# Optimization experiments

Measured on AMD Instinct MI355X. Metric: run time of the kernel, lower is better.

Reference implementation:

```python
"""Two-layer chunk-causal hybrid encoder trunk.

Even layers: one combined input projection feeding two parallel head groups,
  (A) chunked gMLP spatial gating (4 groups, 128-position blocks, block-lower-triangular
      chunk mask) and (B) Conformer convolution module (GLU -> causal depthwise conv(31)
      -> LayerNorm -> swish). Outputs are concatenated into one output projection.
Odd layers: S5-style block-diagonal complex state-space layer (groups of 16 channels,
  64-dim complex diagonal state per group, ZOH, associative scan) -> GELU -> GLU output
  projection.
Every layer then cross-attends (4 heads) into the memory tokens and runs a SwiGLU FFN.
Pre-RMSNorm on every sub-layer, plain residual adds, final RMSNorm.

Inputs:  x (BATCH, SEQ, D_MODEL), mem (BATCH, MEM_LEN, D_MODEL), plus parameters.
Output:  (BATCH, SEQ, D_MODEL).
"""
import math
import jax, jax.numpy as jnp
from jax import lax

D_MODEL = 1024
BATCH = 8
SEQ = 4096
DEPTH = 2

CHUNK = 64
MEM_LEN = 256
EPS = 1e-6
A_WIDTH = 512
A_GROUPS = 4
A_GROUP_DIM = A_WIDTH // A_GROUPS
GMLP_BLOCK = 128
B_WIDTH = 512
CONV_WIDTH = 31
MIX_WIDTH = A_WIDTH + B_WIDTH
IN_WIDTH = 2 * A_WIDTH + 2 * B_WIDTH
C_WIDTH = 512
C_GROUP_CH = 16
C_GROUPS = C_WIDTH // C_GROUP_CH
C_STATE = 64
DT_MIN = 1e-3
DT_MAX = 1e-1
CA_HEADS = 4
CA_HEAD_DIM = D_MODEL // CA_HEADS
FFN_HIDDEN = -(-8 * D_MODEL // (3 * 256)) * 256
N_EVEN = (DEPTH + 1) // 2
N_ODD = DEPTH // 2


def rmsnorm(x, g):
    xf = x.astype(jnp.float32)
    y = xf * lax.rsqrt(jnp.mean(xf * xf, axis=-1, keepdims=True) + EPS)
    return (y * g.astype(jnp.float32)).astype(x.dtype)


def layernorm(x, g=None, b=None):
    xf = x.astype(jnp.float32)
    mu = jnp.mean(xf, axis=-1, keepdims=True)
    xc = xf - mu
    y = xc * lax.rsqrt(jnp.mean(xc * xc, axis=-1, keepdims=True) + EPS)
    if g is not None:
        y = y * g.astype(jnp.float32) + b.astype(jnp.float32)
    return y.astype(x.dtype)


def gmlp_spatial_gate(u, v, w_s, b_s):
    bn, s, _ = v.shape
    v = layernorm(v)
    v = v.reshape(bn, s // GMLP_BLOCK, GMLP_BLOCK, A_GROUPS, A_GROUP_DIM)
    chunk_id = jnp.arange(GMLP_BLOCK) // CHUNK
    mask = chunk_id[None, :] <= chunk_id[:, None]
    w = jnp.where(mask[None], w_s, jnp.zeros_like(w_s))
    sg = jnp.einsum('gij,bnjgc->bnigc', w, v) + b_s.T[None, None, :, :, None]
    return u * sg.reshape(bn, s, A_WIDTH)


def conformer_conv(a, g, conv_w, conv_b, ln_g, ln_b):
    h = a * jax.nn.sigmoid(g)
    h = lax.conv_general_dilated(
        h, conv_w[:, None, :].astype(h.dtype), window_strides=(1,),
        padding=[(CONV_WIDTH - 1, 0)], dimension_numbers=('NWC', 'WIO', 'NWC'),
        feature_group_count=B_WIDTH) + conv_b
    h = layernorm(h, ln_g, ln_b)
    return jax.nn.silu(h)


def _complex_affine_combine(e1, e2):
    a1r, a1i, b1r, b1i = e1
    a2r, a2i, b2r, b2i = e2
    ar = a1r * a2r - a1i * a2i
    ai = a1r * a2i + a1i * a2r
    br = a2r * b1r - a2i * b1i + b2r
    bi = a2r * b1i + a2i * b1r + b2i
    return (ar, ai, br, bi)


def s5_layer(u, lam_re, lam_im, log_dt, b_re, b_im, c_re, c_im, d_skip):
    bn, s, _ = u.shape
    f32 = jnp.float32
    uf = u.astype(f32)
    dt = jnp.exp(log_dt.astype(f32))[:, None]
    lr = lam_re.astype(f32)
    li = lam_im.astype(f32)
    mag = jnp.exp(lr * dt)
    ar = mag * jnp.cos(li * dt)
    ai = mag * jnp.sin(li * dt)
    den = lr * lr + li * li
    qr = ((ar - 1.0) * lr + ai * li) / den
    qi = (ai * lr - (ar - 1.0) * li) / den
    br_ = b_re.astype(f32)
    bi_ = b_im.astype(f32)
    bbr = qr[..., None] * br_ - qi[..., None] * bi_
    bbi = qr[..., None] * bi_ + qi[..., None] * br_
    ug = uf.reshape(bn, s, C_GROUPS, C_GROUP_CH).transpose(1, 0, 2, 3)
    bu_r = jnp.einsum('sbgc,gpc->sbgp', ug, bbr)
    bu_i = jnp.einsum('sbgc,gpc->sbgp', ug, bbi)
    a_r = jnp.broadcast_to(ar[None, None], (s, 1, C_GROUPS, C_STATE))
    a_i = jnp.broadcast_to(ai[None, None], (s, 1, C_GROUPS, C_STATE))
    _, _, xr, xi = lax.associative_scan(_complex_affine_combine, (a_r, a_i, bu_r, bu_i), axis=0)
    y = (jnp.einsum('sbgp,gcp->sbgc', xr, c_re.astype(f32))
         - jnp.einsum('sbgp,gcp->sbgc', xi, c_im.astype(f32)))
    y = y.transpose(1, 0, 2, 3).reshape(bn, s, C_WIDTH) + d_skip.astype(f32) * uf
    return y.astype(u.dtype)


def cross_attention(xn, memn, wq, wk, wv, wo):
    bn, s, _ = xn.shape
    m = memn.shape[1]
    q = (xn @ wq).reshape(bn, s, CA_HEADS, CA_HEAD_DIM)
    k = (memn @ wk).reshape(bn, m, CA_HEADS, CA_HEAD_DIM)
    v = (memn @ wv).reshape(bn, m, CA_HEADS, CA_HEAD_DIM)
    sc = jnp.einsum('bshd,bmhd->bhsm', q, k).astype(jnp.float32) * (CA_HEAD_DIM ** -0.5)
    p = jax.nn.softmax(sc, axis=-1).astype(v.dtype)
    o = jnp.einsum('bhsm,bmhd->bshd', p, v).reshape(bn, s, D_MODEL)
    return o @ wo


def swiglu(xn, wg, wu, wd):
    return (jax.nn.silu(xn @ wg) * (xn @ wu)) @ wd


def setup_inputs(seed: int = 0) -> dict:
    key = jax.random.key(seed)
    ks = iter(jax.random.split(key, 48))

    def nrm(shape, scale):
        return jax.random.normal(next(ks), shape, jnp.float32) * scale

    def gain(shape):
        return 1.0 + nrm(shape, 0.02)

    d, h = D_MODEL, FFN_HIDDEN
    inp = {}
    inp['x'] = nrm((BATCH, SEQ, d), 1.0)
    inp['mem'] = nrm((BATCH, MEM_LEN, d), 1.0)
    inp['e_norm'] = gain((N_EVEN, d))
    inp['e_w_in'] = nrm((N_EVEN, d, IN_WIDTH), d ** -0.5)
    inp['e_gmlp_w'] = nrm((N_EVEN, A_GROUPS, GMLP_BLOCK, GMLP_BLOCK), 0.5 * GMLP_BLOCK ** -0.5)
    inp['e_gmlp_b'] = gain((N_EVEN, A_GROUPS, GMLP_BLOCK))
    inp['e_conv_w'] = nrm((N_EVEN, CONV_WIDTH, B_WIDTH), CONV_WIDTH ** -0.5)
    inp['e_conv_b'] = nrm((N_EVEN, B_WIDTH), 0.02)
    inp['e_conv_ln_g'] = gain((N_EVEN, B_WIDTH))
    inp['e_conv_ln_b'] = nrm((N_EVEN, B_WIDTH), 0.02)
    inp['e_w_out'] = nrm((N_EVEN, MIX_WIDTH, d), MIX_WIDTH ** -0.5)
    inp['o_norm'] = gain((N_ODD, d))
    inp['o_w_in'] = nrm((N_ODD, d, C_WIDTH), d ** -0.5)
    inp['o_lam_re'] = -0.5 + nrm((N_ODD, C_GROUPS, C_STATE), 0.01)
    inp['o_lam_im'] = (math.pi * jnp.arange(C_STATE, dtype=jnp.float32))[None, None, :] + nrm((N_ODD, C_GROUPS, C_STATE), 0.01)
    inp['o_log_dt'] = jax.random.uniform(next(ks), (N_ODD, C_GROUPS), jnp.float32, math.log(DT_MIN), math.log(DT_MAX))
    inp['o_b_re'] = nrm((N_ODD, C_GROUPS, C_STATE, C_GROUP_CH), (2 * C_GROUP_CH) ** -0.5)
    inp['o_b_im'] = nrm((N_ODD, C_GROUPS, C_STATE, C_GROUP_CH), (2 * C_GROUP_CH) ** -0.5)
    inp['o_c_re'] = nrm((N_ODD, C_GROUPS, C_GROUP_CH, C_STATE), (2 * C_STATE) ** -0.5)
    inp['o_c_im'] = nrm((N_ODD, C_GROUPS, C_GROUP_CH, C_STATE), (2 * C_STATE) ** -0.5)
    inp['o_d'] = gain((N_ODD, C_WIDTH))
    inp['o_w_out'] = nrm((N_ODD, C_WIDTH, 2 * d), C_WIDTH ** -0.5)
    inp['ca_norm'] = gain((DEPTH, d))
    inp['ca_mem_norm'] = gain((DEPTH, d))
    inp['ca_wq'] = nrm((DEPTH, d, d), d ** -0.5)
    inp['ca_wk'] = nrm((DEPTH, d, d), d ** -0.5)
    inp['ca_wv'] = nrm((DEPTH, d, d), d ** -0.5)
    inp['ca_wo'] = nrm((DEPTH, d, d), d ** -0.5)
    inp['ffn_norm'] = gain((DEPTH, d))
    inp['ffn_w_gate'] = nrm((DEPTH, d, h), d ** -0.5)
    inp['ffn_w_up'] = nrm((DEPTH, d, h), d ** -0.5)
    inp['ffn_w_down'] = nrm((DEPTH, h, d), h ** -0.5)
    inp['final_norm'] = gain((d,))
    return inp


def reference(x, mem, e_norm, e_w_in, e_gmlp_w, e_gmlp_b, e_conv_w, e_conv_b, e_conv_ln_g,
              e_conv_ln_b, e_w_out, o_norm, o_w_in, o_lam_re, o_lam_im, o_log_dt, o_b_re,
              o_b_im, o_c_re, o_c_im, o_d, o_w_out, ca_norm, ca_mem_norm, ca_wq, ca_wk, ca_wv,
              ca_wo, ffn_norm, ffn_w_gate, ffn_w_up, ffn_w_down, final_norm):
    for i in range(DEPTH):
        j = i // 2
        if i % 2 == 0:
            hn = rmsnorm(x, e_norm[j])
            proj = hn @ e_w_in[j]
            a_u, a_v, b_a, b_g = jnp.split(proj, [A_WIDTH, 2 * A_WIDTH, 2 * A_WIDTH + B_WIDTH], axis=-1)
            out_a = gmlp_spatial_gate(jax.nn.gelu(a_u), jax.nn.gelu(a_v), e_gmlp_w[j], e_gmlp_b[j])
            out_b = conformer_conv(b_a, b_g, e_conv_w[j], e_conv_b[j], e_conv_ln_g[j], e_conv_ln_b[j])
            mix = jnp.concatenate([out_a, out_b], axis=-1) @ e_w_out[j]
        else:
            hn = rmsnorm(x, o_norm[j])
            u = hn @ o_w_in[j]
            y = s5_layer(u, o_lam_re[j], o_lam_im[j], o_log_dt[j], o_b_re[j], o_b_im[j],
                         o_c_re[j], o_c_im[j], o_d[j])
            o = jax.nn.gelu(y) @ o_w_out[j]
            mix = o[..., :D_MODEL] * jax.nn.sigmoid(o[..., D_MODEL:])
        x = x + mix
        x = x + cross_attention(rmsnorm(x, ca_norm[i]), rmsnorm(mem, ca_mem_norm[i]),
                                ca_wq[i], ca_wk[i], ca_wv[i], ca_wo[i])
        x = x + swiglu(rmsnorm(x, ffn_norm[i]), ffn_w_gate[i], ffn_w_up[i], ffn_w_down[i])
    return rmsnorm(x, final_norm)
```

## Files before the change

kernel.hip:

```cpp
#include <hip/hip_runtime.h>
#include <hip/hip_cooperative_groups.h>
#include <cstdio>
#include <cstdint>
namespace cg = cooperative_groups;

#ifndef MK_MULTI
#define MK_MULTI 0
#endif
#ifndef MK_ALIGN
#define MK_ALIGN true
#endif
#ifndef BARPROBE
#define BARPROBE 0
#endif
#ifndef MK_CGSYNC
#define MK_CGSYNC 0
#endif

#define LAS __attribute__((address_space(3)))
typedef unsigned short bf16_t;
typedef short bf16x8 __attribute__((ext_vector_type(8)));
typedef float f32x4 __attribute__((ext_vector_type(4)));
typedef float f32x2 __attribute__((ext_vector_type(2)));
typedef unsigned u32x4 __attribute__((ext_vector_type(4)));
typedef unsigned u32x2 __attribute__((ext_vector_type(2)));

constexpr int T = 32768, D = 1024, SEQ = 4096, NB = 8, MT = 2048, FH = 2816;
constexpr float EPS = 1e-6f;
constexpr int SL = 32;
constexpr int NCH = T / SL;
constexpr int AK = SL * 16 + 128;

constexpr size_t MiB = 1u << 20;
constexpr size_t WS_WIN0 = 0, WS_WOUT0 = 4 * MiB, WS_WOIN = 6 * MiB, WS_WOOUT = 7 * MiB, WS_WQ = 9 * MiB, WS_WK = 13 * MiB, WS_WV = 17 * MiB, WS_WO = 21 * MiB;
constexpr size_t WS_WGU = 25 * MiB, WS_WD = 47 * MiB, WS_GW = 58 * MiB, WS_AL = 59 * MiB, WS_BT3 = 60 * MiB, WS_GM = 80 * MiB, WS_MEMN = 88 * MiB, WS_KL = 92 * MiB, WS_VL = 100 * MiB;
constexpr size_t WS_XB = 110 * MiB, WS_QO = 174 * MiB, WS_P = 238 * MiB, WS_R0 = 302 * MiB;
constexpr size_t WS_WQK = WS_P, WS_WVO = WS_P + 32 * MiB;
constexpr size_t WS_HM = WS_R0, WS_U = WS_R0, WS_V = WS_R0 + 32 * MiB, WS_H = WS_R0 + 64 * MiB, WS_MIX = WS_R0 + 96 * MiB;
constexpr size_t WS_ACOMB = WS_R0, WS_XLOC = WS_R0 + 40 * MiB, WS_Y = WS_R0 + 56 * MiB;
constexpr size_t WS_SS = WS_R0 + 176 * MiB, WS_VST = WS_SS + 2 * MiB, WS_BAR = WS_VST + 1 * MiB, WS_END = WS_BAR + 1 * MiB;
constexpr size_t WGU_L = (size_t)2 * FH * D * 2, WD_L = (size_t)D * FH * 2, WSQ_L = (size_t)D * D * 2;

constexpr int RING_BYTES = 131072, XCH_OFF = RING_BYTES, MISC_OFF = RING_BYTES + 8192, LDS_BYTES = 147456;

__device__ __forceinline__ unsigned cvt_pk_bf16(float lo, float hi) { unsigned r; asm volatile("v_cvt_pk_bf16_f32 %0, %1, %2" : "=v"(r) : "v"(lo), "v"(hi)); return r; }
__device__ __forceinline__ float bf2f(unsigned short b) { return __builtin_bit_cast(float, (unsigned)b << 16); }
__device__ __forceinline__ float bflo(unsigned w) { return __builtin_bit_cast(float, w << 16); }
__device__ __forceinline__ float bfhi(unsigned w) { return __builtin_bit_cast(float, w & 0xffff0000u); }
__device__ __forceinline__ float sigmoid_f(float x) { return __builtin_amdgcn_rcpf(1.0f + __expf(-x)); }
__device__ __forceinline__ float silu_f(float x) { return x * sigmoid_f(x); }
__device__ __forceinline__ float gelu_f(float x) { return x * sigmoid_f(1.5957691216f * (x + 0.044715f * x * x * x)); }
typedef unsigned long long u64;
__device__ __forceinline__ void fx_add(u64* p, float q) { atomicAdd(p, (u64)(long long)(q * 16777216.0f)); }
__device__ __forceinline__ float fx_get(const u64* p) { return (float)(long long)(*p) * (1.0f / 16777216.0f); }
__device__ __forceinline__ float wave_sum(float v) {
#pragma unroll
    for (int o = 1; o < 64; o <<= 1) v += __shfl_xor(v, o);
    return v;
}
__device__ __forceinline__ u32x4 pack8(f32x4 a, f32x4 b) { u32x4 w; w.x = cvt_pk_bf16(a[0], a[1]); w.y = cvt_pk_bf16(a[2], a[3]); w.z = cvt_pk_bf16(b[0], b[1]); w.w = cvt_pk_bf16(b[2], b[3]); return w; }

namespace pg8 {
constexpr int BM = 256, BK = 64, HALF = 128, HTB = HALF * BK * 2, NXCD = 8, WGM = 4;
__device__ __forceinline__ int lds_byte(int r, int c) { const int st = (r >> 4) * 2 + (c >> 5), rr = r & 15, cc = c & 31, ob = rr * 64 + cc * 2; return st * 1024 + (ob ^ (((ob >> 9) & 1) << 5)); }
__device__ __forceinline__ void stage_rc(int b, int& R, int& C) { const int st = b / 1024, sb = b % 1024, swz = sb ^ (((sb >> 9) & 1) << 5); R = (st >> 1) * 16 + swz / 64; C = (st & 1) * 32 + (swz % 64) / 2; }
__device__ __forceinline__ int perm32(int rho) { const int n = rho >> 4, i = rho & 15; return 8 * (i >> 2) + 4 * n + (i & 3); }

struct Unit { int pm, pn, z; };
struct Gemm { const bf16_t* A; const bf16_t* Bt; int lda, ldb, K, nz0; long sAz0, sAz1, sBz0, sBz1; };
struct Sched {
    int nM, nN, per, total, G, c;
    __device__ __forceinline__ void init(int nM_, int nN_, int nz, int G_, int c_) { nM = nM_; nN = nN_; per = nM_ * nN_; total = per * nz; G = G_; c = c_; }
    __device__ __forceinline__ bool next(int i, Unit& u) const {
        const long L = (long)i * G + c; if (L >= total) return false;
        const int z = (int)(L / per); int wgid = (int)(L % per);
        { const int q = per / NXCD, r = per % NXCD, xcd = wgid % NXCD, off = wgid / NXCD; wgid = (xcd < r ? xcd * (q + 1) : r * (q + 1) + (xcd - r) * q) + off; }
        const int nig = WGM * nN, gid = wgid / nig, fm = gid * WGM, gsz = (nM - fm) < WGM ? (nM - fm) : WGM;
        u.pm = fm + ((wgid % nig) % gsz); u.pn = (wgid % nig) / gsz; u.z = z; return true;
    }
};

template <bool ALIGN, class Epi>
__device__ __forceinline__ void gemm_phase(LAS unsigned char* lds, const Gemm g, const Sched& S, const Epi& E, const int tid) {
    const int wid = __builtin_amdgcn_readfirstlane(tid >> 6), lane = tid & 63, wr = wid >> 2, wc = wid & 3, fr = lane & 15, fq = lane >> 4;
    const int nt = g.K / BK;
    unsigned voffA[2], voffB[2];
#pragma unroll
    for (int i = 0; i < 2; ++i) { int R, C; stage_rc(tid * 16 + i * 8192, R, C); const int Rb = (R & ~31) + perm32(R & 31);
        voffA[i] = (unsigned)(R * g.lda + C) * 2u; voffB[i] = (unsigned)(Rb * g.ldb + C) * 2u; }
    const size_t kstep = (size_t)(BK * 2);
    const size_t hsA = (size_t)HALF * g.lda * 2, hsB = (size_t)HALF * g.ldb * 2;
    const unsigned ldsw = (unsigned)wid * 1024u;
    const int aoff = lds_byte(wr * 64 + fr, fq * 8), boff = lds_byte(wc * 32 + fr, fq * 8);
#define PG8_SA(b, h) (((b) * 2 + (h)) * HTB)
#define PG8_SB(b, h) ((4 + (b) * 2 + (h)) * HTB)
#define PG8_STAGE(bufoff, gbase, voff) do { _Pragma("unroll") for (int _i = 0; _i < 2; ++_i) \
        __builtin_amdgcn_global_load_lds((const unsigned*)((const char*)(gbase) + (voff)[_i]), (LAS unsigned*)(lds + (bufoff) + ldsw + _i * 8192), 16, 0, 0); } while (0)
#define PG8_LDA(dst, b, h) do { _Pragma("unroll") for (int m = 0; m < 4; ++m) _Pragma("unroll") for (int k = 0; k < 2; ++k) dst[m][k] = *(const LAS bf16x8*)(lds + PG8_SA(b, h) + aoff + m * 2048 + k * 1024); } while (0)
#define PG8_LDB(dst, b, h) do { _Pragma("unroll") for (int n = 0; n < 2; ++n) _Pragma("unroll") for (int k = 0; k < 2; ++k) dst[n][k] = *(const LAS bf16x8*)(lds + PG8_SB(b, h) + boff + n * 2048 + k * 1024); } while (0)
#define PG8_MMA(ai, bj, At, Bt) do { __builtin_amdgcn_s_setprio(1); _Pragma("unroll") for (int m = 0; m < 4; ++m) _Pragma("unroll") for (int n = 0; n < 2; ++n) _Pragma("unroll") for (int k = 0; k < 2; ++k) \
        acc[ai][bj][m][n] = __builtin_amdgcn_mfma_f32_16x16x32_bf16(Bt[n][k], At[m][k], acc[ai][bj][m][n], 0, 0, 0); __builtin_amdgcn_s_setprio(0); } while (0)
#define PG8_WAIT_V(n) asm volatile("s_waitcnt vmcnt(" #n ")" ::: "memory")
#define PG8_WAIT_L(n) asm volatile("s_waitcnt lgkmcnt(" #n ")" ::: "memory")
#define PG8_BAR __builtin_amdgcn_s_barrier()
#define PG8_SCHED __builtin_amdgcn_sched_barrier(0)
#define PG8_UA(u) ((const char*)g.A + 2 * ((size_t)((u).z % g.nz0) * g.sAz0 + (size_t)((u).z / g.nz0) * g.sAz1 + (size_t)(u).pm * BM * g.lda))
#define PG8_UB(u) ((const char*)g.Bt + 2 * ((size_t)((u).z % g.nz0) * g.sBz0 + (size_t)((u).z / g.nz0) * g.sBz1 + (size_t)(u).pn * BM * g.ldb))
    Unit cur, nxt; int ui = 0;
    if (!S.next(0, cur)) return;
    f32x4 acc[2][2][4][2];
#pragma unroll
    for (int a = 0; a < 2; ++a)
#pragma unroll
        for (int b = 0; b < 2; ++b)
#pragma unroll
            for (int m = 0; m < 4; ++m)
#pragma unroll
                for (int n = 0; n < 2; ++n) acc[a][b][m][n] = (f32x4){0.f, 0.f, 0.f, 0.f};
    bf16x8 At[4][2], B0[2][2], B1[2][2];
    const char* cA = PG8_UA(cur); const char* cB = PG8_UB(cur);
    PG8_STAGE(PG8_SB(0, 0), cB, voffB); PG8_STAGE(PG8_SB(0, 1), cB + hsB, voffB); PG8_STAGE(PG8_SA(0, 0), cA, voffA); PG8_STAGE(PG8_SA(0, 1), cA + hsA, voffA);
    if (wr == 1) PG8_BAR;
    PG8_WAIT_V(2); PG8_BAR;
    PG8_STAGE(PG8_SB(1, 0), cB + kstep, voffB); PG8_STAGE(PG8_SA(1, 0), cA + kstep, voffA); PG8_STAGE(PG8_SB(1, 1), cB + hsB + kstep, voffB);
    PG8_WAIT_V(6); PG8_BAR;
    for (;;) {
        const bool has_next = S.next(ui + 1, nxt);
        const char* nA = has_next ? PG8_UA(nxt) : cA; const char* nB = has_next ? PG8_UB(nxt) : cB;
        for (int t = 0; t < nt; t += 2) {
            const bool last = (t == nt - 2);
            const char* a1 = cA + (size_t)(t + 1) * kstep;
            const char* a2 = last ? nA : cA + (size_t)(t + 2) * kstep; const char* b2 = last ? nB : cB + (size_t)(t + 2) * kstep;
            const char* a3 = a2 + kstep; const char* b3 = b2 + kstep;
            PG8_LDB(B0, 0, 0); PG8_LDB(B1, 0, 1); PG8_SCHED; PG8_LDA(At, 0, 0); PG8_STAGE(PG8_SA(1, 1), a1 + hsA, voffA);
            PG8_WAIT_V(8); PG8_WAIT_L(0); PG8_BAR; PG8_MMA(0, 0, At, B0); PG8_MMA(0, 1, At, B1); PG8_BAR; PG8_SCHED;
            PG8_LDA(At, 0, 1); PG8_STAGE(PG8_SB(0, 0), b2, voffB); PG8_STAGE(PG8_SB(0, 1), b2 + hsB, voffB); PG8_STAGE(PG8_SA(0, 0), a2, voffA);
            PG8_WAIT_V(8); PG8_WAIT_L(0); PG8_BAR; PG8_MMA(1, 0, At, B0); PG8_MMA(1, 1, At, B1); PG8_BAR; PG8_SCHED;
            PG8_LDB(B0, 1, 0); PG8_LDB(B1, 1, 1); PG8_SCHED; PG8_LDA(At, 1, 0); PG8_STAGE(PG8_SA(0, 1), a2 + hsA, voffA);
            PG8_WAIT_V(8); PG8_WAIT_L(0); PG8_BAR; PG8_MMA(0, 0, At, B0); PG8_MMA(0, 1, At, B1); PG8_BAR; PG8_SCHED;
            PG8_LDA(At, 1, 1); PG8_STAGE(PG8_SB(1, 0), b3, voffB); PG8_STAGE(PG8_SB(1, 1), b3 + hsB, voffB); PG8_STAGE(PG8_SA(1, 0), a3, voffA);
            PG8_WAIT_V(8); PG8_WAIT_L(0); PG8_BAR; PG8_MMA(1, 0, At, B0); PG8_MMA(1, 1, At, B1); PG8_BAR; PG8_SCHED;
        }
        if (ALIGN) { if (wr == 0) PG8_BAR; }
        E(acc, cur, wr, wc, fr, fq, lds);
        if (!has_next) break;
#pragma unroll
        for (int a = 0; a < 2; ++a)
#pragma unroll
            for (int b = 0; b < 2; ++b)
#pragma unroll
                for (int m = 0; m < 4; ++m)
#pragma unroll
                    for (int n = 0; n < 2; ++n) acc[a][b][m][n] = (f32x4){0.f, 0.f, 0.f, 0.f};
        cur = nxt; cA = nA; cB = nB; ++ui;
        if (ALIGN) { if (wr == 1) PG8_BAR; }
    }
    PG8_WAIT_V(0);
    if (!ALIGN) { if (wr == 0) PG8_BAR; }
    PG8_BAR;
#undef PG8_SA
#undef PG8_SB
#undef PG8_STAGE
#undef PG8_LDA
#undef PG8_LDB
#undef PG8_MMA
#undef PG8_UA
#undef PG8_UB
}

typedef f32x4 Acc[2][2][4][2];
#define EPI_ARGS Acc& acc, const Unit& u, int wr, int wc, int fr, int fq, LAS unsigned char* lds
__device__ __forceinline__ int efence() { asm volatile("" ::: "memory"); return 1; }
#define ROWLOOP _Pragma("unroll") for (int ai = 0; ai < 2; ++ai) _Pragma("unroll") for (int m = 0; m < 4; ++m) for (int once_ = efence(); once_; once_ = 0)

#define LOAD_RS8(rs, ssp, row0) float rs[2][4]; { u64 raw_[2][4]; _Pragma("unroll") for (int ai = 0; ai < 2; ++ai) _Pragma("unroll") for (int m = 0; m < 4; ++m) raw_[ai][m] = (ssp)[(row0) + ai * 128 + m * 16]; \
    _Pragma("unroll") for (int ai = 0; ai < 2; ++ai) _Pragma("unroll") for (int m = 0; m < 4; ++m) rs[ai][m] = rsqrtf((float)(long long)raw_[ai][m] * (1.0f / 16777216.0f) * (1.0f / D) + EPS); }
struct EpiIn0 {
    const u64* ss; bf16_t* U; bf16_t* V; bf16_t* H; u64* vst;
    __device__ __forceinline__ void operator()(EPI_ARGS) const {
        const int row0 = u.pm * 256 + wr * 64 + fr;
        LOAD_RS8(rs8, ss, row0);
        if (u.pn < 4) {
            bf16_t* dst = (u.pn < 2) ? U : V; const int col0 = (u.pn & 1) * 256 + wc * 32 + 8 * fq; const bool st = u.pn >= 2;
            ROWLOOP { const int row = row0 + ai * 128 + m * 16; const float rs = rs8[ai][m]; float s = 0.f, q = 0.f;
#pragma unroll
                for (int bj = 0; bj < 2; ++bj) { f32x4 v0 = acc[ai][bj][m][0] * rs, v1 = acc[ai][bj][m][1] * rs;
#pragma unroll
                    for (int e = 0; e < 4; ++e) { v0[e] = gelu_f(v0[e]); v1[e] = gelu_f(v1[e]); s += v0[e] + v1[e]; q += v0[e] * v0[e] + v1[e] * v1[e]; }
                    *(u32x4*)(dst + (size_t)row * 512 + col0 + bj * 128) = pack8(v0, v1); }
                if (st) { s += __shfl_xor(s, 16); s += __shfl_xor(s, 32); q += __shfl_xor(q, 16); q += __shfl_xor(q, 32);
                    if (fq == 0) { fx_add(vst + 2 * row, s); fx_add(vst + 2 * row + 1, q); } }
            }
        } else {
            const int col0 = (u.pn - 4) * 128 + wc * 32 + 8 * fq;
            ROWLOOP { const int row = row0 + ai * 128 + m * 16; const float rs = rs8[ai][m]; f32x4 h0, h1;
#pragma unroll
                for (int e = 0; e < 4; ++e) { h0[e] = acc[ai][0][m][0][e] * rs * sigmoid_f(acc[ai][1][m][0][e] * rs); h1[e] = acc[ai][0][m][1][e] * rs * sigmoid_f(acc[ai][1][m][1][e] * rs); }
                *(u32x4*)(H + (size_t)row * 512 + col0) = pack8(h0, h1); }
        }
    }
};
__device__ __forceinline__ void unpack8(u32x4 b, f32x4& o0, f32x4& o1) { o0 = (f32x4){bflo(b.x), bfhi(b.x), bflo(b.y), bfhi(b.y)}; o1 = (f32x4){bflo(b.z), bfhi(b.z), bflo(b.w), bfhi(b.w)}; }
template <bool GLU> struct EpiRes {
    bf16_t* xb; u64* ss; int zrows;
    __device__ __forceinline__ void operator()(EPI_ARGS) const {
        const int row0 = u.z * zrows + u.pm * 256 + wr * 64 + fr;
#pragma unroll
        for (int ai = 0; ai < 2; ++ai) {
            u32x4 pre[4][2];
#pragma unroll
            for (int m = 0; m < 4; ++m) { const int row = row0 + ai * 128 + m * 16;
                if (GLU) pre[m][0] = *(const u32x4*)(xb + (size_t)row * D + u.pn * 128 + wc * 32 + 8 * fq);
                else {
#pragma unroll
                    for (int bj = 0; bj < 2; ++bj) pre[m][bj] = *(const u32x4*)(xb + (size_t)row * D + u.pn * 256 + bj * 128 + wc * 32 + 8 * fq); } }
#pragma unroll
            for (int m = 0; m < 4; ++m) for (int once_ = efence(); once_; once_ = 0) { const int row = row0 + ai * 128 + m * 16; float q = 0.f;
                if (GLU) { const size_t off = (size_t)row * D + u.pn * 128 + wc * 32 + 8 * fq;
                    f32x4 o0, o1; unpack8(pre[m][0], o0, o1);
#pragma unroll
                    for (int e = 0; e < 4; ++e) { o0[e] += acc[ai][0][m][0][e] * sigmoid_f(acc[ai][1][m][0][e]); o1[e] += acc[ai][0][m][1][e] * sigmoid_f(acc[ai][1][m][1][e]);
                        q += o0[e] * o0[e] + o1[e] * o1[e]; }
                    *(u32x4*)(xb + off) = pack8(o0, o1);
                } else {
#pragma unroll
                    for (int bj = 0; bj < 2; ++bj) { const size_t off = (size_t)row * D + u.pn * 256 + bj * 128 + wc * 32 + 8 * fq;
                        f32x4 o0, o1; unpack8(pre[m][bj], o0, o1); o0 += acc[ai][bj][m][0]; o1 += acc[ai][bj][m][1];
#pragma unroll
                        for (int e = 0; e < 4; ++e) q += o0[e] * o0[e] + o1[e] * o1[e];
                        *(u32x4*)(xb + off) = pack8(o0, o1); }
                }
                q += __shfl_xor(q, 16); q += __shfl_xor(q, 32);
                if (fq == 0) fx_add(ss + row, q);
            }
        }
    }
};
struct EpiStore {
    bf16_t* O; int ldc, nz0; long sz0, sz1; const u64* ss; float scale;
    __device__ __forceinline__ void operator()(EPI_ARGS) const {
        bf16_t* base = O + (size_t)(u.z % nz0) * sz0 + (size_t)(u.z / nz0) * sz1; const int row0 = u.pm * 256 + wr * 64 + fr, col0 = u.pn * 256 + wc * 32 + 8 * fq;
        float rs8[2][4];
        if (ss) { LOAD_RS8(t8, ss, row0);
#pragma unroll
            for (int ai = 0; ai < 2; ++ai)
#pragma unroll
                for (int m = 0; m < 4; ++m) rs8[ai][m] = t8[ai][m] * scale; }
        else {
#pragma unroll
            for (int ai = 0; ai < 2; ++ai)
#pragma unroll
                for (int m = 0; m < 4; ++m) rs8[ai][m] = scale; }
        ROWLOOP { const int row = row0 + ai * 128 + m * 16; const float rs = rs8[ai][m];
#pragma unroll
            for (int bj = 0; bj < 2; ++bj) *(u32x4*)(base + (size_t)row * ldc + col0 + bj * 128) = pack8(acc[ai][bj][m][0] * rs, acc[ai][bj][m][1] * rs); }
    }
};
struct EpiSoftmax {
    bf16_t* P; const u64* ss;
    __device__ __forceinline__ void operator()(EPI_ARGS) const {
        LAS float* X = (LAS float*)(lds + XCH_OFF); LAS float* Y = X + 1024;
        const int grow0 = u.z * SEQ + u.pm * 256 + wr * 64 + fr;
        LOAD_RS8(rs8, ss, grow0);
        ROWLOOP { const int r = ai * 128 + wr * 64 + m * 16 + fr; const float sc = rs8[ai][m] * 0.0625f; float mx = -3.0e38f;
#pragma unroll
            for (int bj = 0; bj < 2; ++bj)
#pragma unroll
                for (int n = 0; n < 2; ++n) { acc[ai][bj][m][n] = acc[ai][bj][m][n] * sc;
#pragma unroll
                    for (int e = 0; e < 4; ++e) mx = fmaxf(mx, acc[ai][bj][m][n][e]); }
            mx = fmaxf(mx, __shfl_xor(mx, 16)); mx = fmaxf(mx, __shfl_xor(mx, 32));
            if (fq == 0) X[r * 4 + wc] = mx; }
        asm volatile("s_waitcnt lgkmcnt(0)" ::: "memory"); __builtin_amdgcn_s_barrier(); asm volatile("" ::: "memory");
        ROWLOOP { const int r = ai * 128 + wr * 64 + m * 16 + fr; const f32x4 xm = *(const LAS f32x4*)(X + r * 4); const float mx = fmaxf(fmaxf(xm[0], xm[1]), fmaxf(xm[2], xm[3])); float s = 0.f;
#pragma unroll
            for (int bj = 0; bj < 2; ++bj)
#pragma unroll
                for (int n = 0; n < 2; ++n)
#pragma unroll
                    for (int e = 0; e < 4; ++e) { const float p = __expf(acc[ai][bj][m][n][e] - mx); acc[ai][bj][m][n][e] = p; s += p; }
            s += __shfl_xor(s, 16); s += __shfl_xor(s, 32);
            if (fq == 0) Y[r * 4 + wc] = s; }
        asm volatile("s_waitcnt lgkmcnt(0)" ::: "memory"); __builtin_amdgcn_s_barrier(); asm volatile("" ::: "memory");
        ROWLOOP { const int r = ai * 128 + wr * 64 + m * 16 + fr; const f32x4 ys = *(const LAS f32x4*)(Y + r * 4); const float inv = 1.0f / ((ys[0] + ys[1]) + (ys[2] + ys[3]));
#pragma unroll
            for (int bj = 0; bj < 2; ++bj) *(u32x4*)(P + (size_t)(u.z * SEQ + u.pm * 256 + r) * D + u.pn * 256 + bj * 128 + wc * 32 + 8 * fq) = pack8(acc[ai][bj][m][0] * inv, acc[ai][bj][m][1] * inv); }
    }
};
struct EpiFfn1 {
    const u64* ss; bf16_t* HM;
    __device__ __forceinline__ void operator()(EPI_ARGS) const {
        const int row0 = u.pm * 256 + wr * 64 + fr, col0 = u.pn * 128 + wc * 32 + 8 * fq;
        LOAD_RS8(rs8, ss, row0);
        ROWLOOP { const int row = row0 + ai * 128 + m * 16; const float rs = rs8[ai][m]; f32x4 h0, h1;
#pragma unroll
            for (int e = 0; e < 4; ++e) { h0[e] = silu_f(acc[ai][0][m][0][e] * rs) * (acc[ai][1][m][0][e] * rs); h1[e] = silu_f(acc[ai][0][m][1][e] * rs) * (acc[ai][1][m][1][e] * rs); }
            *(u32x4*)(HM + (size_t)row * FH + col0) = pack8(h0, h1); }
    }
};
struct EpiOin {
    const u64* ss; bf16_t* AC;
    __device__ __forceinline__ void operator()(EPI_ARGS) const {
        const int row0 = u.pm * 256 + wr * 64 + fr;
        LOAD_RS8(rs8, ss, row0);
        ROWLOOP { const int row = row0 + ai * 128 + m * 16; const float rs = rs8[ai][m];
#pragma unroll
            for (int bj = 0; bj < 2; ++bj) { const int col = u.pn * 256 + bj * 128 + wc * 32 + 8 * fq;
                *(u32x4*)(AC + (size_t)(col >> 4) * NCH * AK + (size_t)(row / SL) * AK + (row % SL) * 16 + (col & 8)) = pack8(acc[ai][bj][m][0] * rs, acc[ai][bj][m][1] * rs); } }
    }
};
struct EpiS5State {
    float* XL;
    __device__ __forceinline__ void operator()(EPI_ARGS) const {
        const int row0 = u.pm * 256 + wr * 64 + fr, col0 = wc * 32 + 8 * fq;
        ROWLOOP { const int row = row0 + ai * 128 + m * 16; float* p = XL + (size_t)u.z * NCH * 128 + (size_t)row * 128 + col0;
            *(f32x4*)p = acc[ai][0][m][0]; *(f32x4*)(p + 4) = acc[ai][0][m][1]; }
    }
};
struct EpiS5Out {
    const bf16_t* AC; const float* dsk; bf16_t* Y;
    __device__ __forceinline__ void operator()(EPI_ARGS) const {
        const int g = u.z, row0 = u.pm * 256 + wr * 64 + fr;
        f32x4 dv[2][2];
#pragma unroll
        for (int bj = 0; bj < 2; ++bj) { const int ch = g * 16 + ((u.pn * 256 + bj * 128 + wc * 32 + 8 * fq) & 8); dv[bj][0] = *(const f32x4*)(dsk + ch); dv[bj][1] = *(const f32x4*)(dsk + ch + 4); }
#pragma unroll
        for (int ai = 0; ai < 2; ++ai) {
            u32x4 pre[4][2];
#pragma unroll
            for (int m = 0; m < 4; ++m)
#pragma unroll
                for (int bj = 0; bj < 2; ++bj) pre[m][bj] = *(const u32x4*)(AC + (size_t)g * NCH * AK + (size_t)(row0 + ai * 128 + m * 16) * AK + u.pn * 256 + bj * 128 + wc * 32 + 8 * fq);
#pragma unroll
            for (int m = 0; m < 4; ++m) for (int once_ = efence(); once_; once_ = 0) { const int row = row0 + ai * 128 + m * 16;
#pragma unroll
                for (int bj = 0; bj < 2; ++bj) { const int col = u.pn * 256 + bj * 128 + wc * 32 + 8 * fq, k = col >> 4, ch = g * 16 + (col & 8);
                    f32x4 u0, u1; unpack8(pre[m][bj], u0, u1);
                    f32x4 y0 = acc[ai][bj][m][0] + dv[bj][0] * u0, y1 = acc[ai][bj][m][1] + dv[bj][1] * u1;
#pragma unroll
                    for (int e = 0; e < 4; ++e) { y0[e] = gelu_f(y0[e]); y1[e] = gelu_f(y1[e]); }
                    *(u32x4*)(Y + (size_t)(row * SL + k) * 512 + ch) = pack8(y0, y1); } }
        }
    }
};
}

#define XB_TMO      128
#define XB_XCNT(j)  (256  + 64 * (j))
#define XB_XSUB(j)  (1280 + 64 * (j))
#define XB_XGEN(j)  (2304 + 64 * (j))
#define XB_TOP      3328
#define XB_TOPGEN   3392
#define XCD_BAR_WORDS 3456
#define XB_SPIN_CAP (1u << 22)
__device__ __forceinline__ unsigned xb_ld(unsigned* p)              { return __hip_atomic_load(p, __ATOMIC_RELAXED, __HIP_MEMORY_SCOPE_AGENT); }
__device__ __forceinline__ unsigned xb_add(unsigned* p, unsigned v) { return __hip_atomic_fetch_add(p, v, __ATOMIC_RELAXED, __HIP_MEMORY_SCOPE_AGENT); }
__device__ __forceinline__ unsigned xb_xcc_id() { return (unsigned)__builtin_amdgcn_s_getreg((3 << 11) | 20) & 0xFu; }
#define XB_SPIN(cond, bar) do { unsigned _sp = 0; while (cond) { __builtin_amdgcn_s_sleep(1); \
    if ((++_sp & 255u) == 0u) { if (xb_ld(&(bar)[XB_TMO])) break; if (_sp > XB_SPIN_CAP) { atomicAdd(&(bar)[XB_TMO], 1u); break; } } } } while (0)
struct XcdBarrier { unsigned* bar; unsigned x; volatile LAS unsigned* st; };
__device__ __forceinline__ XcdBarrier xcd_barrier_post(unsigned* bar, volatile LAS unsigned* st) {
    XcdBarrier b; b.bar = bar; b.x = xb_xcc_id(); b.st = st;
    if (threadIdx.x == 0) (void)xb_add(&bar[XB_XCNT(b.x)], 1u);
    return b;
}
__device__ __forceinline__ void xcd_barrier_complete(unsigned* bar, unsigned x, unsigned& nloc, unsigned& nx) {
    const unsigned G = gridDim.x * gridDim.y * gridDim.z;
    unsigned sum, cnt, mine, sp = 0u;
    for (;;) {
        sum = 0u; cnt = 0u; mine = 0u;
#pragma unroll
        for (unsigned j = 0; j < 16; ++j) { const unsigned c = xb_ld(&bar[XB_XCNT(j)]); sum += c; cnt += (c > 0u) ? 1u : 0u; mine = (j == x) ? c : mine; }
        if (sum == G) break;
        __builtin_amdgcn_s_sleep(1);
        if ((++sp & 255u) == 0u) { if (xb_ld(&bar[XB_TMO])) break; if (sp > XB_SPIN_CAP) { atomicAdd(&bar[XB_TMO], 1u); break; } }
    }
    nloc = mine > 0u ? mine : 1u; nx = cnt > 0u ? cnt : 1u;
}
__device__ __forceinline__ void xcd_barrier(const XcdBarrier& b) {
    asm volatile("s_waitcnt vmcnt(0)" ::: "memory");
    __syncthreads();
    if (threadIdx.x == 0) {
        unsigned* bar = b.bar;
        __builtin_amdgcn_s_waitcnt(0);
        unsigned nloc = b.st[0], nx = b.st[1];
        if (nloc == 0u) { xcd_barrier_complete(bar, b.x, nloc, nx); b.st[0] = nloc; b.st[1] = nx; }
        const unsigned old = xb_add(&bar[XB_XSUB(b.x)], 1u);
        const unsigned gen = old / nloc;
        if (old + 1u == (gen + 1u) * nloc) {
            __builtin_amdgcn_fence(__ATOMIC_RELEASE, "agent");
// ... 211 lines not shown
constexpr int CONV_N_A = (512 + 256 + 256 + 512 + 256 + 256 + 256 + 2 * 3 * 512) / 4, CONV_N_B = CONV_N_A + 3 * 1408 / 4, CONV_N_C = CONV_N_B + 3 * 1408 / 4;
#define CONV_RANGE(lo_, hi_, wv_, nwv_) { LAS float* scr_ = (LAS float*)(lds + wave * 16384); \
        for (int it = (lo_) + (wv_); it < (hi_); it += (nwv_)) { ConvP c0{}; f32x4 v0[32]; { ConvP cp{}; CONVLOOKUP(cp, it); c0 = cp; } conv_load(c0, v0, lane); conv_store(c0, v0, scr_, lane); } }

typedef const __attribute__((address_space(4))) Args* KArgP;
__device__ __forceinline__ KArgP fresh_args() { KArgP p = (KArgP)__builtin_amdgcn_kernarg_segment_ptr(); asm volatile("" : "+s"(p)); return p; }

__global__ void __launch_bounds__(512, 2) trunk_fwd(Args args_unused) {
    extern __shared__ __attribute__((aligned(16))) unsigned char lds_raw[];
    LAS unsigned char* lds = (LAS unsigned char*)lds_raw;
    cg::grid_group grid = cg::this_grid();
    { volatile LAS unsigned* MISC0 = (volatile LAS unsigned*)(lds + MISC_OFF); if (threadIdx.x < 32) MISC0[threadIdx.x] = 0u; }
    __syncthreads();
    int lo, hi;
    { KArgP ap = fresh_args(); lo = ap->ph_lo; hi = ap->ph_hi; }
#if !MK_MULTI && !MK_CGSYNC
    { KArgP ap = fresh_args(); (void)xcd_barrier_post((unsigned*)(ap->ws + WS_BAR), (volatile LAS unsigned*)(lds + MISC_OFF) + 8); }
#endif
    int nsync = 0;
#if MK_MULTI
#define SEAM(k) do { } while (0)
#elif MK_CGSYNC
#define SEAM(k) do { if (rep_ + 1 == nrep_ && (k) + 1 < hi) grid.sync(); } while (0)
#else
#define SEAM(k) do { if (rep_ + 1 == nrep_ && (k) + 1 < hi) { if (hi > 1000) grid.sync(); else { KArgP ap_ = fresh_args(); XcdBarrier xb_; xb_.bar = (unsigned*)(ap_->ws + WS_BAR); xb_.x = xb_xcc_id(); xb_.st = (volatile LAS unsigned*)(lds + MISC_OFF) + 8; xcd_barrier(xb_); if (BARPROBE) xcd_barrier(xb_); } ++nsync; } } while (0)
#endif
#ifndef ONLY
#define ONLY -1
#endif
#ifndef REPMASK
#define REPMASK 0
#endif
#define PHASE(id, k) if ((ONLY < 0 || ONLY == (id)) && lo <= (k) && (k) < hi) for (int rep_ = 0, nrep_ = (((REPMASK) >> (id)) & 1) ? 2 : 1; rep_ < nrep_; ++rep_)
    (void)nsync;
#define LOCALS KArgP ap = fresh_args(); unsigned char* ws = ap->ws; float* out = ap->out; const float* x_in = ap->in[0]; \
    int tid_ = threadIdx.x, G_ = gridDim.x, bx_ = blockIdx.x; asm volatile("" : "+v"(tid_), "+s"(G_), "+s"(bx_)); \
    const int tid = tid_, lane = tid & 63, wave = __builtin_amdgcn_readfirstlane(tid >> 6), G = G_, bx = bx_, gw = bx * 8 + wave, NGW = G * 8; \
    bf16_t* XB = (bf16_t*)(ws + WS_XB); u64* SS = (u64*)(ws + WS_SS); u64* VST = (u64*)(ws + WS_VST); bf16_t* QO = (bf16_t*)(ws + WS_QO); \
    bf16_t* HM = (bf16_t*)(ws + WS_HM); bf16_t* MEMN = (bf16_t*)(ws + WS_MEMN); bf16_t* KL = (bf16_t*)(ws + WS_KL); bf16_t* VL = (bf16_t*)(ws + WS_VL); \
    bf16_t* U = (bf16_t*)(ws + WS_U); bf16_t* V = (bf16_t*)(ws + WS_V); bf16_t* H = (bf16_t*)(ws + WS_H); bf16_t* MIX = (bf16_t*)(ws + WS_MIX); \
    bf16_t* AC = (bf16_t*)(ws + WS_ACOMB); float* XL = (float*)(ws + WS_XLOC); bf16_t* Y = (bf16_t*)(ws + WS_Y); u64* SSa = SS + (size_t)(3 * l) * T; \
    (void)out; (void)x_in; (void)lane; (void)gw; (void)NGW; (void)XB; (void)VST; (void)QO; (void)HM; (void)MEMN; (void)KL; (void)VL; (void)U; (void)V; (void)H; (void)MIX; (void)AC; (void)XL; (void)Y; (void)SSa; (void)wave;

    PHASE(0, 0) { const int l = 0; LOCALS
        { f32x4* z = (f32x4*)(SS + T); const int n4 = 7 * T * 2 / 4; for (int i = bx * 512 + tid; i < n4; i += G * 512) z[i] = (f32x4){0.f, 0.f, 0.f, 0.f};
          f32x4* z2 = (f32x4*)VST; const int m4 = 2 * T * 2 / 4; for (int i = bx * 512 + tid; i < m4; i += G * 512) z2[i] = (f32x4){0.f, 0.f, 0.f, 0.f}; }
        CONV_RANGE(0, CONV_N_A, gw, NGW);
        { const int nb5 = (G > 64) ? G - 32 : G;
          if (bx < nb5) { const int NW5 = nb5 * 8;
              for (int m = gw * 4; m < T; m += NW5 * 4) rows_to_bf16<false, 4>(x_in + (size_t)m * D, XB + (size_t)m * D, SS + m, lane);
              for (int m = gw * 4; m < MT; m += NW5 * 4) rows_to_bf16<true, 4>(ap->in[1] + (size_t)m * D, MEMN + (size_t)m * D, nullptr, lane); } }
        for (int i = bx * 512 + tid; i < 2 * D * D / 8; i += G * 512) { const int l2 = i / (D * D / 8), e = (i % (D * D / 8)) * 8, k = e >> 10; const float gk = ap->in[22][l2 * D + k];
            const f32x4 a = *(const f32x4*)(ap->in[24] + (size_t)l2 * D * D + e), b = *(const f32x4*)(ap->in[24] + (size_t)l2 * D * D + e + 4);
            *(u32x4*)((bf16_t*)(ws + WS_WQ) + (size_t)l2 * D * D + e) = pack8(a * gk, b * gk); }
        { bf16_t* GW = (bf16_t*)(ws + WS_GW); const float* w = ap->in[4];
          for (int i = bx * 512 + tid; i < 4 * 128 * 128 / 2; i += G * 512) { const int e = 2 * i, ii = (e >> 7) & 127, jj = e & 127; const bool keep = (jj >> 6) <= (ii >> 6);
              ((unsigned*)GW)[i] = keep ? cvt_pk_bf16(w[e], w[e + 1]) : 0u; } }
        __syncthreads();
        for (int g = G - 1 - bx; g < 32; g += G)
            s5_setup(g, lds, ap->in[13], ap->in[14], ap->in[15], ap->in[16], ap->in[17], ap->in[18], ap->in[19], (bf16_t*)(ws + WS_BT3), (bf16_t*)(ws + WS_GM), (float*)(ws + WS_AL), tid);
        SEAM(0);
    }
#pragma unroll 1
    for (int l = 0; l < 2; ++l) {
        const int pb = 3 + 12 * l;
        if (l == 0) {
            PHASE(2, pb + 0) { LOCALS
                pg8::Gemm g{XB, (const bf16_t*)(ws + WS_WIN0), D, D, D, 1, 0, 0, 0, 0}; pg8::Sched S; S.init(T / 256, 2048 / 256, 1, G, bx);
                { pg8::EpiIn0 E{SSa, U, V, H, VST}; pg8::gemm_phase<MK_ALIGN>(lds, g, S, E, tid); }
                { pg8::Gemm g{MEMN, (const bf16_t*)(ws + WS_WK), D, D, D, 2, 0, 0, (long)D * D, 0}; pg8::Sched S; S.init(MT / 256, D / 256, 2, G, bx);
                  pg8::EpiStore E{KL, D, 2, (long)MT * D, 0, nullptr, 1.0f}; pg8::gemm_phase<MK_ALIGN>(lds, g, S, E, tid); }
                { pg8::Gemm g{MEMN, (const bf16_t*)(ws + WS_WV), D, D, D, 2, 0, 0, (long)D * D, 0}; pg8::Sched S; S.init(MT / 256, D / 256, 2, G, (bx + G / 2) % G);
                  pg8::EpiStore E{VL, D, 2, (long)MT * D, 0, nullptr, 1.0f}; pg8::gemm_phase<MK_ALIGN>(lds, g, S, E, tid); }
                if ((G & 3) == 0) { const int hG = G / 2, qG = G / 4; if ((bx % hG) >= qG) { const int ii = (bx / hG) * qG + (bx % hG) - qG; CONV_RANGE(CONV_N_A, CONV_N_B, ii * 8 + wave, hG * 8); } }
                else CONV_RANGE(CONV_N_A, CONV_N_B, gw, NGW);
                SEAM(pb + 0);
            }
            PHASE(3, pb + 1) { LOCALS
                for (int i = bx; i < 1024; i += G) gmlp_unit(i, lds, U, V, VST, (const bf16_t*)(ws + WS_GW), ap->in[5], MIX, tid);
                conv_units(bx, G, 1024, lds, H, ap->in[6], ap->in[7], ap->in[8], ap->in[9], MIX, tid);
#pragma unroll 1
                for (int l2 = 0; l2 < 2; ++l2) {
                    { pg8::Gemm g{KL + (size_t)l2 * MT * D, (const bf16_t*)(ws + WS_WQ) + (size_t)l2 * D * D, D, D, 256, 4, 256, 256L * D, 256, 0}; pg8::Sched S; S.init(1, 4, 32, G, bx);
                      pg8::EpiStore E{(bf16_t*)(ws + WS_WQK) + (size_t)l2 * 8 * D * D, D, 4, 256L * D, (long)D * D, nullptr, 1.0f}; pg8::gemm_phase<MK_ALIGN>(lds, g, S, E, tid); }
                    { pg8::Gemm g{(const bf16_t*)(ws + WS_WO) + (size_t)l2 * D * D, VL + (size_t)l2 * MT * D, D, D, 256, 4, 256, 0, 256, 256L * D}; pg8::Sched S; S.init(4, 1, 32, G, (bx + G / 2) % G);
                      pg8::EpiStore E{(bf16_t*)(ws + WS_WVO) + (size_t)l2 * 8 * D * D, D, 4, 256, (long)D * D, nullptr, 1.0f}; pg8::gemm_phase<MK_ALIGN>(lds, g, S, E, tid); }
                }
                SEAM(pb + 1);
            }
            PHASE(4, pb + 2) { LOCALS
                pg8::Gemm g{MIX, (const bf16_t*)(ws + WS_WOUT0), D, D, D, 1, 0, 0, 0, 0}; pg8::Sched S; S.init(T / 256, D / 256, 1, G, bx);
                pg8::EpiRes<false> E{XB, SSa + T, 0}; pg8::gemm_phase<MK_ALIGN>(lds, g, S, E, tid);
                SEAM(pb + 2);
            }
        } else {
            PHASE(5, pb + 0) { LOCALS
                pg8::Gemm g{XB, (const bf16_t*)(ws + WS_WOIN), D, D, D, 1, 0, 0, 0, 0}; pg8::Sched S; S.init(T / 256, 512 / 256, 1, G, bx);
                pg8::EpiOin E{SSa, AC}; pg8::gemm_phase<MK_ALIGN>(lds, g, S, E, tid);
                SEAM(pb + 0);
            }
            PHASE(6, pb + 1) { LOCALS
                pg8::Gemm g{AC, (const bf16_t*)(ws + WS_GM), AK, 512, 512, 32, (long)NCH * AK, 0, 256L * 512, 0}; pg8::Sched S; S.init(NCH / 256, 1, 32, G, bx);
                pg8::EpiS5State E{XL}; pg8::gemm_phase<MK_ALIGN>(lds, g, S, E, tid);
                if (G > 128) { if (bx >= 128) CONV_RANGE(CONV_N_B, CONV_N_C, (bx - 128) * 8 + wave, (G - 128) * 8); }
                else CONV_RANGE(CONV_N_B, CONV_N_C, gw, NGW);
                SEAM(pb + 1);
            }
            PHASE(7, pb + 2) { LOCALS
                if (wave == 0) {
#pragma unroll 1
                    for (int idx = bx * 64 + lane; idx < NB * 32 * 64; idx += G * 64) { const int p = idx & 63, g = (idx >> 6) & 31, b = idx >> 11;
                        const float* AL = (const float*)(ws + WS_AL); const float ar = AL[(g * 64 + p) * 2], ai = AL[(g * 64 + p) * 2 + 1];
                        const float* xl = XL + (size_t)g * NCH * 128 + (size_t)(b * (SEQ / SL)) * 128; bf16_t* ac = AC + (size_t)g * NCH * AK + (size_t)(b * (SEQ / SL)) * AK + 512;
                        float xr = 0.f, xi = 0.f;
#pragma unroll 1
                        for (int c0 = 0; c0 < SEQ / SL; c0 += 32) { float lr[32], li[32];
#pragma unroll
                            for (int i = 0; i < 32; ++i) { lr[i] = xl[(size_t)(c0 + i) * 128 + p]; li[i] = xl[(size_t)(c0 + i) * 128 + 64 + p]; }
#pragma unroll
                            for (int i = 0; i < 32; ++i) { const unsigned pk = cvt_pk_bf16(xr, xi); ac[(size_t)(c0 + i) * AK + p] = (bf16_t)(pk & 0xffffu); ac[(size_t)(c0 + i) * AK + 64 + p] = (bf16_t)(pk >> 16);
                                const float nr = ar * xr - ai * xi + lr[i], ni = ar * xi + ai * xr + li[i]; xr = nr; xi = ni; } }
                    }
                }
                SEAM(pb + 2);
            }
            PHASE(8, pb + 3) { LOCALS
                pg8::Gemm g{AC, (const bf16_t*)(ws + WS_BT3), AK, AK, AK, 32, (long)NCH * AK, 0, 512L * AK, 0}; pg8::Sched S; S.init(NCH / 256, 2, 32, G, bx);
                pg8::EpiS5Out E{AC, ap->in[20], Y}; pg8::gemm_phase<MK_ALIGN>(lds, g, S, E, tid);
                SEAM(pb + 3);
            }
            PHASE(9, pb + 4) { LOCALS
                pg8::Gemm g{Y, (const bf16_t*)(ws + WS_WOOUT), 512, 512, 512, 1, 0, 0, 0, 0}; pg8::Sched S; S.init(T / 256, 2048 / 256, 1, G, bx);
                pg8::EpiRes<true> E{XB, SSa + T, 0}; pg8::gemm_phase<MK_ALIGN>(lds, g, S, E, tid);
                SEAM(pb + 4);
            }
        }
        PHASE(10, pb + 5) { LOCALS
            pg8::Gemm g{XB, (const bf16_t*)(ws + WS_WQK) + (size_t)l * 8 * D * D, D, D, D, 8, (long)SEQ * D, 0, (long)D * D, 0}; pg8::Sched S; S.init(SEQ / 256, D / 256, 8, G, bx);
            pg8::EpiSoftmax E{QO, SSa + T}; pg8::gemm_phase<true>(lds, g, S, E, tid);
            SEAM(pb + 5);
        }
        PHASE(13, pb + 6) { LOCALS
            pg8::Gemm g{QO, (const bf16_t*)(ws + WS_WVO) + (size_t)l * 8 * D * D, D, D, D, 8, (long)SEQ * D, 0, (long)D * D, 0}; pg8::Sched S; S.init(SEQ / 256, D / 256, 8, G, bx);
            pg8::EpiRes<false> E{XB, SSa + 2 * T, SEQ}; pg8::gemm_phase<MK_ALIGN>(lds, g, S, E, tid);
            SEAM(pb + 6);
        }
        PHASE(14, pb + 9) { LOCALS
            pg8::Gemm g{XB, (const bf16_t*)(ws + WS_WGU + l * WGU_L), D, D, D, 1, 0, 0, 0, 0}; pg8::Sched S; S.init(T / 256, 2 * FH / 256, 1, G, bx);
            pg8::EpiFfn1 E{SSa + 2 * T, HM}; pg8::gemm_phase<MK_ALIGN>(lds, g, S, E, tid);
            SEAM(pb + 9);
        }
        PHASE(15, pb + 10) { LOCALS
            pg8::Gemm g{HM, (const bf16_t*)(ws + WS_WD + l * WD_L), FH, FH, FH, 1, 0, 0, 0, 0}; pg8::Sched S; S.init(T / 256, D / 256, 1, G, bx);
            pg8::EpiRes<false> E{XB, SSa + 3 * T, 0}; pg8::gemm_phase<MK_ALIGN>(lds, g, S, E, tid);
            SEAM(pb + 10);
        }
    }
    PHASE(16, 27) { const int l = 0; LOCALS
        const u64* ssf = SS + (size_t)6 * T; const float* gf = ap->in[32];
        const f32x4 ga = *(const f32x4*)(gf + 8 * lane), gb = *(const f32x4*)(gf + 8 * lane + 4), gc = *(const f32x4*)(gf + 512 + 8 * lane), gd = *(const f32x4*)(gf + 512 + 8 * lane + 4);
        for (int m = gw * 4; m < T; m += NGW * 4) { u32x4 v[4][2]; float rs[4];
#pragma unroll
            for (int r = 0; r < 4; ++r) { rs[r] = rsqrtf(fx_get(ssf + m + r) * (1.0f / D) + EPS); const bf16_t* xr = XB + (size_t)(m + r) * D + 8 * lane; v[r][0] = *(const u32x4*)xr; v[r][1] = *(const u32x4*)(xr + 512); }
#pragma unroll
            for (int r = 0; r < 4; ++r) { float* orow = out + (size_t)(m + r) * D + 8 * lane; f32x4 a0, a1, b0, b1; pg8::unpack8(v[r][0], a0, a1); pg8::unpack8(v[r][1], b0, b1);
                *(f32x4*)orow = a0 * rs[r] * ga; *(f32x4*)(orow + 4) = a1 * rs[r] * gb; *(f32x4*)(orow + 512) = b0 * rs[r] * gc; *(f32x4*)(orow + 516) = b1 * rs[r] * gd; } }
    }
}

extern "C" void kernel_launch(void* const* d_in, const int* in_sizes, int n_in, void* d_out, int out_size, void* d_ws, size_t ws_size, hipStream_t stream) {
    static int grid = 0;
    if (grid == 0) {
        if (n_in != 33 || in_sizes[0] != T * D || out_size != T * D || ws_size < WS_END) { fprintf(stderr, "kernel_launch: unexpected shapes (n_in %d, in0 %d, out %d, ws %zu < %zu)\n", n_in, n_in > 0 ? in_sizes[0] : -1, out_size, ws_size, (size_t)WS_END); grid = -1; return; }
        int dev = 0, cus = 0, per_cu = 0;
        hipGetDevice(&dev); hipDeviceGetAttribute(&cus, hipDeviceAttributeMultiprocessorCount, dev);
        if (hipFuncSetAttribute((const void*)trunk_fwd, hipFuncAttributeMaxDynamicSharedMemorySize, LDS_BYTES) != hipSuccess) { fprintf(stderr, "kernel_launch: hipFuncSetAttribute failed\n"); grid = -1; return; }
        if (hipOccupancyMaxActiveBlocksPerMultiprocessor(&per_cu, (const void*)trunk_fwd, 512, LDS_BYTES) != hipSuccess || per_cu < 1) { fprintf(stderr, "kernel_launch: occupancy query says %d\n", per_cu); per_cu = 1; }
        (void)hipGetLastError();
        grid = cus * 1;
        if (grid <= 0) grid = 256;
    }
    if (grid < 0) return;
    Args a{};
    for (int i = 0; i < 33; ++i) a.in[i] = (const float*)d_in[i];
    a.out = (float*)d_out; a.ws = (unsigned char*)d_ws;
#if !MK_MULTI && !MK_CGSYNC
    (void)hipMemsetAsync((char*)d_ws + WS_BAR, 0, XCD_BAR_WORDS * 4, stream);
#endif
#if MK_MULTI
    for (int p = 0; p < NPHASE; ++p) {
        if (p == 1 || p == 2 || p == 6 || p == 7 || p == 10 || p == 11 || p == 14 || p == 22 || p == 23 || p == 26) continue;
        a.ph_lo = p; a.ph_hi = p + 1; void* kargs[] = {&a};
        hipError_t e = hipLaunchCooperativeKernel((const void*)trunk_fwd, dim3(grid), dim3(512), kargs, LDS_BYTES, stream);
        if (e != hipSuccess) { fprintf(stderr, "kernel_launch: launch of phase %d failed: %s\n", p, hipGetErrorString(e)); break; }
    }
#else
    a.ph_lo = 0; a.ph_hi = NPHASE; void* kargs[] = {&a};
    hipError_t e = hipLaunchCooperativeKernel((const void*)trunk_fwd, dim3(grid), dim3(512), kargs, LDS_BYTES, stream);
    if (e != hipSuccess) fprintf(stderr, "kernel_launch: cooperative launch failed: %s (grid %d)\n", hipGetErrorString(e), grid);
#endif
}
```

Before: 1.949 ms.

## Fuse final RMSNorm into last FFN down-projection epilogue with per-row-tile counters

For the last layer's FFN down-projection, the epilogue adds the residual, accumulates row sum-of-squares, then waits on a per-row-block atomic counter until all 4 column tiles of that 256-row block have contributed. It then applies the final RMSNorm and writes fp32 output directly, skipping the final grid-wide barrier and the separate normalization pass that reread XB. This relies on all tiles of a row block being co-resident, with a spin wait bounded by a timeout. The spin can stall workgroups and serialize tile completion.

Measured after the change: 1.931 ms. No clear change (-1.0%).

```diff
diff --git a/kernel.hip b/kernel.hip
--- a/kernel.hip
+++ b/kernel.hip
@@ -38,7 +38,7 @@
 constexpr size_t WS_WQK = WS_P, WS_WVO = WS_P + 32 * MiB;
 constexpr size_t WS_HM = WS_R0, WS_U = WS_R0, WS_V = WS_R0 + 32 * MiB, WS_H = WS_R0 + 64 * MiB, WS_MIX = WS_R0 + 96 * MiB;
 constexpr size_t WS_ACOMB = WS_R0, WS_XLOC = WS_R0 + 40 * MiB, WS_Y = WS_R0 + 56 * MiB;
-constexpr size_t WS_SS = WS_R0 + 176 * MiB, WS_VST = WS_SS + 2 * MiB, WS_BAR = WS_VST + 1 * MiB, WS_END = WS_BAR + 1 * MiB;
+constexpr size_t WS_SS = WS_R0 + 176 * MiB, WS_VST = WS_SS + 2 * MiB, WS_BAR = WS_VST + 1 * MiB, WS_PCNT = WS_BAR + 16384  , WS_END = WS_BAR + 1 * MiB;
 constexpr size_t WGU_L = (size_t)2 * FH * D * 2, WD_L = (size_t)D * FH * 2, WSQ_L = (size_t)D * D * 2;
 
 constexpr int RING_BYTES = 131072, XCH_OFF = RING_BYTES, MISC_OFF = RING_BYTES + 8192, LDS_BYTES = 147456;
@@ -236,6 +236,47 @@
         }
     }
 };
+struct EpiResFinal {
+    const bf16_t* xb; u64* ss; unsigned* cnt; const float* gain; float* out;
+    __device__ __forceinline__ void operator()(EPI_ARGS) const {
+        const int row0 = u.pm * 256 + wr * 64 + fr, cofs = u.pn * 256 + wc * 32 + 8 * fq, wid = wr * 4 + wc;
+#pragma unroll
+        for (int ai = 0; ai < 2; ++ai) {
+            u32x4 pre[4][2];
+#pragma unroll
+            for (int m = 0; m < 4; ++m)
+#pragma unroll
+                for (int bj = 0; bj < 2; ++bj) pre[m][bj] = *(const u32x4*)(xb + (size_t)(row0 + ai * 128 + m * 16) * D + cofs + bj * 128);
+#pragma unroll
+            for (int m = 0; m < 4; ++m) for (int once_ = efence(); once_; once_ = 0) { const int row = row0 + ai * 128 + m * 16; float q = 0.f;
+#pragma unroll
+                for (int bj = 0; bj < 2; ++bj) { f32x4 o0, o1; unpack8(pre[m][bj], o0, o1); o0 += acc[ai][bj][m][0]; o1 += acc[ai][bj][m][1];
+#pragma unroll
+                    for (int e = 0; e < 4; ++e) q += o0[e] * o0[e] + o1[e] * o1[e];
+                    acc[ai][bj][m][0] = o0; acc[ai][bj][m][1] = o1; }
+                q += __shfl_xor(q, 16); q += __shfl_xor(q, 32);
+                if (fq == 0) fx_add(ss + row, q); }
+        }
+        asm volatile("s_waitcnt vmcnt(0)" ::: "memory");
+        unsigned* c = cnt + 64 * u.pm;
+        if (fr == 0 && fq == 0) __hip_atomic_fetch_add(c, 1u, __ATOMIC_RELAXED, __HIP_MEMORY_SCOPE_AGENT);
+        if (wid == 0) { unsigned sp = 0;
+            while (__hip_atomic_load(c, __ATOMIC_RELAXED, __HIP_MEMORY_SCOPE_AGENT) < 32u) { __builtin_amdgcn_s_sleep(1); if (++sp > (1u << 22)) break; } }
+        asm volatile("s_waitcnt vmcnt(0) lgkmcnt(0)" ::: "memory"); __builtin_amdgcn_s_barrier(); asm volatile("" ::: "memory");
+        float rs8[2][4];
+#pragma unroll
+        for (int ai = 0; ai < 2; ++ai)
+#pragma unroll
+            for (int m = 0; m < 4; ++m) { const u64 raw = __hip_atomic_load(ss + row0 + ai * 128 + m * 16, __ATOMIC_RELAXED, __HIP_MEMORY_SCOPE_AGENT);
+                rs8[ai][m] = rsqrtf((float)(long long)raw * (1.0f / 16777216.0f) * (1.0f / D) + EPS); }
+        f32x4 gv[2][2];
+#pragma unroll
+        for (int bj = 0; bj < 2; ++bj) { gv[bj][0] = *(const f32x4*)(gain + cofs + bj * 128); gv[bj][1] = *(const f32x4*)(gain + cofs + bj * 128 + 4); }
+        ROWLOOP { float* orow = out + (size_t)(row0 + ai * 128 + m * 16) * D + cofs; const float rs = rs8[ai][m];
+#pragma unroll
+            for (int bj = 0; bj < 2; ++bj) { *(f32x4*)(orow + bj * 128) = acc[ai][bj][m][0] * rs * gv[bj][0]; *(f32x4*)(orow + bj * 128 + 4) = acc[ai][bj][m][1] * rs * gv[bj][1]; } }
+    }
+};
 struct EpiStore {
     bf16_t* O; int ldc, nz0; long sz0, sz1; const u64* ss; float scale;
     __device__ __forceinline__ void operator()(EPI_ARGS) const {
@@ -753,11 +794,12 @@
         }
         PHASE(15, pb + 10) { LOCALS
             pg8::Gemm g{HM, (const bf16_t*)(ws + WS_WD + l * WD_L), FH, FH, FH, 1, 0, 0, 0, 0}; pg8::Sched S; S.init(T / 256, D / 256, 1, G, bx);
-            pg8::EpiRes<false> E{XB, SSa + 3 * T, 0}; pg8::gemm_phase<MK_ALIGN>(lds, g, S, E, tid);
-            SEAM(pb + 10);
+            if (l == 1 && G == 256 && !MK_MULTI) { pg8::EpiResFinal E{XB, SSa + 3 * T, (unsigned*)(ws + WS_PCNT), ap->in[32], out}; pg8::gemm_phase<true>(lds, g, S, E, tid); }
+            else { pg8::EpiRes<false> E{XB, SSa + 3 * T, 0}; pg8::gemm_phase<MK_ALIGN>(lds, g, S, E, tid); SEAM(pb + 10); }
         }
     }
     PHASE(16, 27) { const int l = 0; LOCALS
+        if (G != 256 || MK_MULTI) {
         const u64* ssf = SS + (size_t)6 * T; const float* gf = ap->in[32];
         const f32x4 ga = *(const f32x4*)(gf + 8 * lane), gb = *(const f32x4*)(gf + 8 * lane + 4), gc = *(const f32x4*)(gf + 512 + 8 * lane), gd = *(const f32x4*)(gf + 512 + 8 * lane + 4);
         for (int m = gw * 4; m < T; m += NGW * 4) { u32x4 v[4][2]; float rs[4];
@@ -766,6 +808,7 @@
 #pragma unroll
             for (int r = 0; r < 4; ++r) { float* orow = out + (size_t)(m + r) * D + 8 * lane; f32x4 a0, a1, b0, b1; pg8::unpack8(v[r][0], a0, a1); pg8::unpack8(v[r][1], b0, b1);
                 *(f32x4*)orow = a0 * rs[r] * ga; *(f32x4*)(orow + 4) = a1 * rs[r] * gb; *(f32x4*)(orow + 512) = b0 * rs[r] * gc; *(f32x4*)(orow + 516) = b1 * rs[r] * gd; } }
+        }
     }
 }
 
@@ -786,7 +829,7 @@
     for (int i = 0; i < 33; ++i) a.in[i] = (const float*)d_in[i];
     a.out = (float*)d_out; a.ws = (unsigned char*)d_ws;
 #if !MK_MULTI && !MK_CGSYNC
-    (void)hipMemsetAsync((char*)d_ws + WS_BAR, 0, XCD_BAR_WORDS * 4, stream);
+    (void)hipMemsetAsync((char*)d_ws + WS_BAR, 0, 16384 + 128 * 256, stream);
 #endif
 #if MK_MULTI
     for (int p = 0; p < NPHASE; ++p) {
```
